# Kernel optimization log

Measured on AMD Instinct MI355X. Metric: run time of the kernel, lower is better.

Reference implementation:

```python
"""Hybrid decoder trunk, one inference step for two request groups sharing weights.

Each of the DEPTH layers is: x += W_o [GatedDeltaNet(h) ; ChunkGMLP(h)], h = RMSNorm(x)
(parallel head groups reading one combined input projection), then x += SqReLU-MLP(RMSNorm(x)).
A final RMSNorm closes the trunk.

Inputs:
  x_prompt    (BATCH, SEQ, D_MODEL)            new sequences, positions 0..SEQ-1
  x_sample    (DEC_BATCH, DEC_SEQ, D_MODEL)    new tokens at positions PAST_LEN..PAST_LEN+DEC_SEQ-1
  state_delta (DEPTH, DEC_BATCH, H_A, DK, DV)  gated-delta recurrent matrix per layer/head
  state_conv  (DEPTH, DEC_BATCH, CONV_W-1, QKV_DIM) last pre-conv q/k/v rows per layer
  weights (leading DEPTH axis where per-layer)
Outputs (tuple):
  y_prompt              (BATCH, SEQ, D_MODEL)
  y_sample              (DEC_BATCH, DEC_SEQ, D_MODEL)
  new_delta_prompt      (DEPTH, BATCH, H_A, DK, DV)
  new_conv_prompt       (DEPTH, BATCH, CONV_W-1, QKV_DIM)
  new_delta_sample      (DEPTH, DEC_BATCH, H_A, DK, DV)
  new_conv_sample       (DEPTH, DEC_BATCH, CONV_W-1, QKV_DIM)
  new_gmlp_v_sample     (DEPTH, DEC_BATCH, DEC_SEQ, W_B)  normalised v rows of the new gMLP chunk
"""
import math
import jax, jax.numpy as jnp
from jax import lax

D_MODEL = 1024
BATCH = 8
SEQ = 2048
DEPTH = 4
DEC_BATCH = 128
DEC_SEQ = 1

MIX_W = D_MODEL
H_A = D_MODEL // 256
DK = 128
DV = 128
W_A = H_A * DV
QKV_DIM = 2 * H_A * DK + H_A * DV
CONV_W = 4
DN_CHUNK = 64
W_B = MIX_W - W_A
H_B = 4
DH_B = W_B // H_B
GM_CHUNK = 128
D_FF = 4 * D_MODEL
OFF_G = QKV_DIM
OFF_A = OFF_G + W_A
OFF_B = OFF_A + H_A
OFF_U = OFF_B + H_A
OFF_V = OFF_U + W_B
PROJ_DIM = OFF_V + W_B
EPS = 1e-6


def rmsnorm(x, g):
    xf = x.astype(jnp.float32)
    y = xf * lax.rsqrt(jnp.mean(xf * xf, axis=-1, keepdims=True) + EPS)
    return (y * g.astype(jnp.float32)).astype(x.dtype)


def l2norm(x):
    return x * lax.rsqrt(jnp.sum(x * x, axis=-1, keepdims=True) + EPS)


def causal_conv(x, buf, w):
    L = x.shape[1]
    xp = jnp.concatenate([buf.astype(x.dtype), x], axis=1)
    y = xp[:, 0:L] * w[0]
    for j in range(1, CONV_W):
        y = y + xp[:, j:j + L] * w[j]
    return y, xp[:, L:]


def gated_delta_chunked(q, k, v, gdec, beta, S0):
    B, L, H, _ = q.shape
    C = DN_CHUNK
    N = L // C
    q = q.reshape(B, N, C, H, DK)
    k = k.reshape(B, N, C, H, DK)
    v = v.reshape(B, N, C, H, DV)
    beta = beta.reshape(B, N, C, H)
    gc = jnp.cumsum(gdec.reshape(B, N, C, H), axis=2)
    gct = jnp.swapaxes(gc, 2, 3)
    idx = jnp.arange(C)
    lower = idx[:, None] >= idx[None, :]
    strict = idx[:, None] > idx[None, :]
    diff = gct[..., :, None] - gct[..., None, :]
    decay = jnp.where(lower, jnp.exp(jnp.where(lower, diff, 0.0)), 0.0)
    k_beta = k * beta[..., None]
    v_beta = v * beta[..., None]
    kk = jnp.einsum('bnihd,bnjhd->bnhij', k_beta, k) * decay
    eye = jnp.eye(C, dtype=jnp.float32)
    A = eye + jnp.where(strict, kk, 0.0)
    T = lax.linalg.triangular_solve(A, jnp.broadcast_to(eye, A.shape), left_side=True,
                                    lower=True, unit_diagonal=True)
    u = jnp.einsum('bnhij,bnjhd->bnhid', T, v_beta)
    w = jnp.einsum('bnhij,bnjhd->bnhid', T, k_beta * jnp.exp(gc)[..., None])
    qk = jnp.einsum('bnihd,bnjhd->bnhij', q, k) * decay

    def step(S, inp):
        q_n, k_n, u_n, w_n, qk_n, g_n = inp
        v_new = u_n - jnp.einsum('bhid,bhde->bhie', w_n, S)
        o = (jnp.einsum('bihd,bhde->bhie', q_n, S) * jnp.exp(g_n)[..., None]
             + jnp.einsum('bhij,bhje->bhie', qk_n, v_new))
        g_last = g_n[..., -1]
        k_dec = k_n * jnp.swapaxes(jnp.exp(g_last[..., None] - g_n), 1, 2)[..., None]
        S = S * jnp.exp(g_last)[..., None, None] + jnp.einsum('bihd,bhie->bhde', k_dec, v_new)
        return S, o

    xs = (jnp.moveaxis(q, 1, 0), jnp.moveaxis(k, 1, 0), jnp.moveaxis(u, 1, 0),
          jnp.moveaxis(w, 1, 0), jnp.moveaxis(qk, 1, 0), jnp.moveaxis(gct, 1, 0))
    S, o = lax.scan(step, S0, xs)
    o = jnp.transpose(o, (1, 0, 3, 2, 4)).reshape(B, L, H, DV)
    return o, S


def gated_delta_recurrent(q, k, v, gdec, beta, S0):
    def step(S, inp):
        q_t, k_t, v_t, g_t, b_t = inp
        S = S * jnp.exp(g_t)[..., None, None]
        kv = jnp.einsum('bhd,bhde->bhe', k_t, S)
        delta = (v_t - kv) * b_t[..., None]
        S = S + jnp.einsum('bhd,bhe->bhde', k_t, delta)
        o = jnp.einsum('bhd,bhde->bhe', q_t, S)
        return S, o

    xs = (jnp.moveaxis(q, 1, 0), jnp.moveaxis(k, 1, 0), jnp.moveaxis(v, 1, 0),
          jnp.moveaxis(gdec, 1, 0), jnp.moveaxis(beta, 1, 0))
    S, o = lax.scan(step, S0, xs)
    return jnp.moveaxis(o, 0, 1), S


def spatial_gate(u, vb, w_s, b_s):
    B, L, _ = u.shape
    c = min(L, GM_CHUNK)
    idx = jnp.arange(c)
    wm = jnp.where(idx[:, None] >= idx[None, :], w_s[:, :c, :c], 0.0).astype(vb.dtype)
    vc = vb.reshape(B, L // c, c, H_B, DH_B)
    s = jnp.einsum('hij,bnjhd->bnihd', wm, vc) + jnp.swapaxes(b_s[:, :c], 0, 1)[:, :, None].astype(vb.dtype)
    return u * s.reshape(B, L, W_B)


def mixer(h, conv_buf, S0, w_in, conv_w, A_log, dt_bias, o_norm_g, v_norm_g, w_s, b_s, w_o, chunked):
    B, L, _ = h.shape
    p = h @ w_in
    qkv, new_buf = causal_conv(p[..., :QKV_DIM], conv_buf, conv_w)
    qkv = jax.nn.silu(qkv).astype(jnp.float32)
    q = l2norm(qkv[..., :H_A * DK].reshape(B, L, H_A, DK)) * (DK ** -0.5)
    k = l2norm(qkv[..., H_A * DK:2 * H_A * DK].reshape(B, L, H_A, DK))
    v = qkv[..., 2 * H_A * DK:].reshape(B, L, H_A, DV)
    a = p[..., OFF_A:OFF_B].astype(jnp.float32)
    bl = p[..., OFF_B:OFF_U].astype(jnp.float32)
    gdec = -jnp.exp(A_log.astype(jnp.float32)) * jax.nn.softplus(a + dt_bias.astype(jnp.float32))
    beta = jax.nn.sigmoid(bl)
    S0f = S0.astype(jnp.float32)
    if chunked:
        o, S = gated_delta_chunked(q, k, v, gdec, beta, S0f)
    else:
        o, S = gated_delta_recurrent(q, k, v, gdec, beta, S0f)
    gate = p[..., OFF_G:OFF_A].astype(jnp.float32).reshape(B, L, H_A, DV)
    o_a = (rmsnorm(o, o_norm_g) * jax.nn.silu(gate)).reshape(B, L, W_A).astype(h.dtype)
    u = p[..., OFF_U:OFF_V]
    vb = rmsnorm(p[..., OFF_V:], v_norm_g)
    o_b = spatial_gate(u, vb, w_s, b_s)
    y = jnp.concatenate([o_a, o_b], axis=-1) @ w_o
    return y, new_buf, S.astype(S0.dtype), vb


def ffn(h, w_up, w_down):
    return jnp.square(jax.nn.relu(h @ w_up)) @ w_down


def setup_inputs(seed: int = 0) -> dict:
    key = jax.random.key(seed)
    ks = jax.random.split(key, 20)
    f32 = jnp.float32

    def nrm(k, shape, scale):
        return jax.random.normal(k, shape, f32) * scale

    dt = jnp.exp(jax.random.uniform(ks[8], (DEPTH, H_A), f32, math.log(1e-3), math.log(1e-1)))
    return {
        'x_prompt': nrm(ks[0], (BATCH, SEQ, D_MODEL), 1.0),
        'x_sample': nrm(ks[1], (DEC_BATCH, DEC_SEQ, D_MODEL), 1.0),
        'state_delta': nrm(ks[2], (DEPTH, DEC_BATCH, H_A, DK, DV), 0.05),
        'state_conv': nrm(ks[3], (DEPTH, DEC_BATCH, CONV_W - 1, QKV_DIM), 1.0),
        'norm_mix_g': 1.0 + nrm(ks[4], (DEPTH, D_MODEL), 0.05),
        'w_in': nrm(ks[5], (DEPTH, D_MODEL, PROJ_DIM), D_MODEL ** -0.5),
        'conv_w': nrm(ks[6], (DEPTH, CONV_W, QKV_DIM), CONV_W ** -0.5),
        'A_log': jnp.log(jax.random.uniform(ks[7], (DEPTH, H_A), f32, 1.0, 16.0)),
        'dt_bias': dt + jnp.log(-jnp.expm1(-dt)),
        'o_norm_g': 1.0 + nrm(ks[9], (DEPTH, DV), 0.05),
        'v_norm_g': 1.0 + nrm(ks[10], (DEPTH, W_B), 0.05),
        'w_s': nrm(ks[11], (DEPTH, H_B, GM_CHUNK, GM_CHUNK), GM_CHUNK ** -0.5),
        'b_s': 1.0 + nrm(ks[12], (DEPTH, H_B, GM_CHUNK), 0.1),
        'w_o': nrm(ks[13], (DEPTH, MIX_W, D_MODEL), MIX_W ** -0.5),
        'norm_ffn_g': 1.0 + nrm(ks[14], (DEPTH, D_MODEL), 0.05),
        'w_up': nrm(ks[15], (DEPTH, D_MODEL, D_FF), D_MODEL ** -0.5),
        'w_down': nrm(ks[16], (DEPTH, D_FF, D_MODEL), D_FF ** -0.5),
        'norm_f_g': 1.0 + nrm(ks[17], (D_MODEL,), 0.05),
    }


def reference(x_prompt, x_sample, state_delta, state_conv, norm_mix_g, w_in, conv_w, A_log,
              dt_bias, o_norm_g, v_norm_g, w_s, b_s, w_o, norm_ffn_g, w_up, w_down, norm_f_g):
    xp, xs = x_prompt, x_sample
    conv0 = jnp.zeros((xp.shape[0], CONV_W - 1, QKV_DIM), xp.dtype)
    S0p = jnp.zeros((xp.shape[0], H_A, DK, DV), state_delta.dtype)
    dp_list, cp_list, ds_list, cs_list, vs_list = [], [], [], [], []
    for l in range(DEPTH):
        lp = (w_in[l], conv_w[l], A_log[l], dt_bias[l], o_norm_g[l], v_norm_g[l], w_s[l], b_s[l], w_o[l])
        yp, cp, Sp, _ = mixer(rmsnorm(xp, norm_mix_g[l]), conv0, S0p, *lp, chunked=True)
        ys, cs, Ss, vrows = mixer(rmsnorm(xs, norm_mix_g[l]), state_conv[l], state_delta[l], *lp, chunked=False)
        xp = xp + yp
        xs = xs + ys
        xp = xp + ffn(rmsnorm(xp, norm_ffn_g[l]), w_up[l], w_down[l])
        xs = xs + ffn(rmsnorm(xs, norm_ffn_g[l]), w_up[l], w_down[l])
        dp_list.append(Sp)
        cp_list.append(cp)
        ds_list.append(Ss)
        cs_list.append(cs)
        vs_list.append(vrows)
    y_prompt = rmsnorm(xp, norm_f_g)
    y_sample = rmsnorm(xs, norm_f_g)
    new_delta_prompt = jnp.stack(dp_list)
    new_conv_prompt = jnp.stack(cp_list)
    new_delta_sample = jnp.stack(ds_list)
    new_conv_sample = jnp.stack(cs_list)
    new_gmlp_v_sample = jnp.stack(vs_list)
    return (y_prompt, y_sample, new_delta_prompt, new_conv_prompt, new_delta_sample, new_conv_sample, new_gmlp_v_sample)
```

## Files before the change

### kernel.hip

```cpp
#include <hip/hip_runtime.h>
#include <hip/hip_cooperative_groups.h>
#include <cstdio>
namespace cg = cooperative_groups;

#define LAS __attribute__((address_space(3)))
#define DI __device__ __forceinline__
typedef unsigned short bf16_t;
typedef short bf16x8 __attribute__((ext_vector_type(8)));
typedef float f32x4 __attribute__((ext_vector_type(4)));
typedef float f32x2 __attribute__((ext_vector_type(2)));
typedef float f32x16 __attribute__((ext_vector_type(16)));
typedef unsigned u32x4 __attribute__((ext_vector_type(4)));
typedef unsigned u32x2 __attribute__((ext_vector_type(2)));
typedef __bf16 bf2_t __attribute__((ext_vector_type(2)));
typedef unsigned u32x8 __attribute__((ext_vector_type(8)));

#ifndef SUBSEL
#define SUBSEL -1
#endif
#define SUB(x) (SUBSEL < 0 || SUBSEL == (x))
#ifndef SUBSEL2
#define SUBSEL2 -1
#endif
#define SUB2(x) (SUBSEL2 < 0 || SUBSEL2 == (x))
// ... 139 lines not shown
            const char* a1 = cA + (size_t)(t + 1) * kstep;
            const char* a2 = last ? nA : cA + (size_t)(t + 2) * kstep; const char* b2 = last ? nB : cB + (size_t)(t + 2) * kstep;
            const char* a3 = a2 + kstep; const char* b3 = b2 + kstep;
            PG8_LDB(B0, 0, 0); PG8_SCHED; PG8_LDA(At, 0, 0); PG8_STAGE(PG8_SA(1, 1), a1 + hstep, voffA);
            PG8_WAIT_L(8); PG8_BAR; PG8_WAIT_L(0); PG8_MMA(0, 0, At, B0); PG8_BAR; PG8_SCHED;
            PG8_LDB(B1, 0, 1); PG8_STAGE(PG8_SB(0, 0), b2, voffB);
            PG8_BAR; PG8_WAIT_L(0); PG8_MMA(0, 1, At, B1); PG8_BAR;
            PG8_LDA(At, 0, 1); PG8_STAGE(PG8_SA(0, 0), a2, voffA);
            PG8_BAR; PG8_WAIT_L(0); PG8_MMA(1, 0, At, B0); PG8_BAR; PG8_SCHED;
            PG8_STAGE(PG8_SB(0, 1), b2 + hstep, voffB);
            PG8_WAIT_V(6); PG8_BAR; PG8_MMA(1, 1, At, B1); PG8_BAR;
            PG8_LDB(B0, 1, 0); PG8_SCHED; PG8_LDA(At, 1, 0); PG8_STAGE(PG8_SA(0, 1), a2 + hstep, voffA);
            PG8_WAIT_L(8); PG8_BAR; PG8_WAIT_L(0); PG8_MMA(0, 0, At, B0); PG8_BAR; PG8_SCHED;
            PG8_LDB(B1, 1, 1); PG8_STAGE(PG8_SB(1, 0), b3, voffB);
            PG8_BAR; PG8_WAIT_L(0); PG8_MMA(0, 1, At, B1); PG8_BAR;
            PG8_LDA(At, 1, 1); PG8_STAGE(PG8_SA(1, 0), a3, voffA);
            PG8_BAR; PG8_WAIT_L(0); PG8_MMA(1, 0, At, B0); PG8_BAR; PG8_SCHED;
            PG8_STAGE(PG8_SB(1, 1), b3 + hstep, voffB);
            PG8_WAIT_V(6); PG8_BAR; PG8_MMA(1, 1, At, B1); PG8_BAR;
        }
        E(acc, cur, wr, wc, fr, fq);
        if (!has_next) break;
#pragma unroll
        for (int a = 0; a < 2; ++a)
#pragma unroll
            for (int b = 0; b < 2; ++b)
#pragma unroll
                for (int m = 0; m < 4; ++m)
#pragma unroll
                    for (int n = 0; n < 2; ++n) acc[a][b][m][n] = (f32x4){0.f, 0.f, 0.f, 0.f};
        cur = nxt; cA = nA; cB = nB; ++ui;
    }
    PG8_WAIT_V(0);
    if (wr == 0) PG8_BAR;
    PG8_BAR;
#undef PG8_SA
#undef PG8_SB
#undef PG8_STAGE
#undef PG8_LDA
#undef PG8_LDB
#undef PG8_MMA
#undef PG8_WAIT_V
#undef PG8_WAIT_L
#undef PG8_BAR
#undef PG8_SCHED
}
struct EpiScaleBf16 {
    bf16_t* O; int ldc; const float* ssq; int act; float* vss; const float* og;
    DI void operator()(const f32x4 (&acc)[2][2][4][2], const Unit& u, int wr, int wc, int fr, int fq) const {
        const int row0 = u.pm * BM + wr * 64 + fr, col0 = u.pn * BM + wc * 32 + 8 * fq;
#pragma unroll
        for (int ai = 0; ai < 2; ++ai)
#pragma unroll
            for (int m = 0; m < 4; ++m) { const int row = row0 + ai * HALF + m * 16; const float rs = rsqrtf(ssq_sum(ssq + (size_t)row * 16) * (1.0f / DM) + EPS);
                bf16_t* rowp = O + (size_t)row * ldc + col0; float vs = 0.f;
#pragma unroll
                for (int bj = 0; bj < 2; ++bj) { f32x4 v0 = acc[ai][bj][m][0] * rs, v1 = acc[ai][bj][m][1] * rs;
                    if (act) {
#pragma unroll
                        for (int j = 0; j < 4; ++j) { const float a = fmaxf(v0[j], 0.f), b = fmaxf(v1[j], 0.f); v0[j] = a * a; v1[j] = b * b; } }
                    if (og != nullptr && (u.pn == 6 || u.pn == 7)) { const float* gp = og + ((col0 + bj * HALF) & 127); const f32x4 g0 = *(const f32x4*)gp, g1 = *(const f32x4*)(gp + 4);
#pragma unroll
                        for (int j = 0; j < 4; ++j) { v0[j] = silu_f(v0[j]) * g0[j]; v1[j] = silu_f(v1[j]) * g1[j]; } }
                    u32x4 w; w.x = pk2(v0[0], v0[1]); w.y = pk2(v0[2], v0[3]); w.z = pk2(v1[0], v1[1]); w.w = pk2(v1[2], v1[3]);
                    *(u32x4*)(rowp + bj * HALF) = w;
                    vs += (v0[0] * v0[0] + v0[1] * v0[1]) + (v0[2] * v0[2] + v0[3] * v0[3]) + (v1[0] * v1[0] + v1[1] * v1[1]) + (v1[2] * v1[2] + v1[3] * v1[3]); }
                if (vss != nullptr && u.pn >= 10) { { const int ln = fq * 16 + fr; vs += xlane(vs, ln ^ 16); vs += xlane(vs, ln ^ 32); } if (fq == 0) vss[(size_t)row * 8 + (u.pn - 10) * 4 + wc] = vs; } }
    }
};
struct EpiResid {
    bf16_t* xb; float* ssq;
    DI void operator()(const f32x4 (&acc)[2][2][4][2], const Unit& u, int wr, int wc, int fr, int fq) const {
        const int row0 = u.pm * BM + wr * 64 + fr, col0 = u.pn * BM + wc * 32 + 8 * fq;
#pragma unroll
        for (int ai = 0; ai < 2; ++ai)
#pragma unroll
            for (int m = 0; m < 4; ++m) { const int row = row0 + ai * HALF + m * 16; const size_t off = (size_t)row * DM + col0; float ss = 0.f;
#pragma unroll
                for (int bj = 0; bj < 2; ++bj) {
                    const u32x4 b = *(const u32x4*)(xb + off + bj * HALF);
                    const f32x4 o0 = (f32x4){bflo(b.x), bfhi(b.x), bflo(b.y), bfhi(b.y)} + acc[ai][bj][m][0], o1 = (f32x4){bflo(b.z), bfhi(b.z), bflo(b.w), bfhi(b.w)} + acc[ai][bj][m][1];
                    u32x4 w; w.x = pk2(o0[0], o0[1]); w.y = pk2(o0[2], o0[3]); w.z = pk2(o1[0], o1[1]); w.w = pk2(o1[2], o1[3]);
                    *(u32x4*)(xb + off + bj * HALF) = w;
                    ss += (o0[0] * o0[0] + o0[1] * o0[1]) + (o0[2] * o0[2] + o0[3] * o0[3]) + (o1[0] * o1[0] + o1[1] * o1[1]) + (o1[2] * o1[2] + o1[3] * o1[3]); }
                { const int ln = fq * 16 + fr; ss += xlane(ss, ln ^ 16); ss += xlane(ss, ln ^ 32); }
                if (fq == 0) ssq[(size_t)row * 16 + u.pn * 4 + wc] = ss;
                asm volatile("" ::: "memory"); }
    }
};
}

struct Args { const float* in[18]; float* out; unsigned char* ws; int ph_lo, ph_hi; };
struct Ctx {
    const float *x_prompt, *x_sample, *state_delta, *state_conv, *norm_mix_g, *w_in, *conv_w, *A_log, *dt_bias, *o_norm_g, *v_norm_g, *w_s, *b_s, *w_o, *norm_ffn_g, *w_up, *w_down, *norm_f_g;
    float* out; unsigned char* ws;
    int lane, wave, gw, ngw, bx, nb;
};
#define WSP(T, off) ((T*)(c.ws + (off)))

DI void transpose_item(const float* W, int K, int N, const float* kscale, bf16_t* WT, bf16_t* WAB, int mode, int item, int nblk, LAS float* scr, int lane) {
    const int kb = item / nblk, nb = item % nblk, k0 = 64 * kb, n0 = 64 * nb;
    const int c4 = lane & 15, rsub = lane >> 4;
    const bool cval = n0 + 4 * c4 + 3 < N;
#pragma unroll 4
    for (int kk = 0; kk < 64; kk += 4) { const int row = kk + rsub;
        f32x4 v = (f32x4){0.f, 0.f, 0.f, 0.f}; if (cval) { v = *(const f32x4*)(W + (size_t)(k0 + row) * N + n0 + 4 * c4); if (kscale) v = v * kscale[k0 + row]; }
        LAS float* p = scr + row * 65 + 4 * c4; p[0] = v.x; p[1] = v.y; p[2] = v.z; p[3] = v.w; }
    asm volatile("s_waitcnt lgkmcnt(0)" ::: "memory");
    const int kc = lane & 7;
#pragma unroll
    for (int it = 0; it < 8; ++it) { const int n = 8 * it + (lane >> 3), ns = n0 + n; const LAS float* s = scr + (8 * kc) * 65 + n;
        u32x4 o; o.x = pk2(s[0 * 65], s[1 * 65]); o.y = pk2(s[2 * 65], s[3 * 65]); o.z = pk2(s[4 * 65], s[5 * 65]); o.w = pk2(s[6 * 65], s[7 * 65]);
        if (ns < N) {
            bf16_t* rowp;
            if (mode == 0) rowp = WT + (size_t)ns * K;
            else rowp = ns < 2048 ? WT + (size_t)ns * K : (ns < 2056 ? WAB + (size_t)(ns - 2048) * K : WT + (size_t)(ns - 8) * K);
            *(u32x4*)(rowp + k0 + 8 * kc) = o; } }
    asm volatile("s_waitcnt lgkmcnt(0)" ::: "memory");
}
DI void phase_prologue(const Ctx& c, LAS unsigned char* lds) {
    LAS float* scr = (LAS float*)(lds + c.wave * 18432);
    constexpr int I_IN = 16 * 49, I_O = 16 * 16, I_UP = 16 * 64, I_DN = 64 * 16, I_L = I_IN + I_O + I_UP + I_DN;
    for (int it = c.gw; it < DEPTH * I_L; it += c.ngw) {
        const int l = it / I_L; int r = it % I_L;
        if (r < I_IN) { transpose_item(c.w_in + (size_t)l * DM * PROJ, DM, PROJ, c.norm_mix_g + l * DM, WSP(bf16_t, WS_WIN) + (size_t)l * NP * DM, WSP(bf16_t, WS_WAB) + (size_t)l * 16 * DM, 1, r, 49, scr, c.lane); continue; } r -= I_IN;
        if (r < I_O) { transpose_item(c.w_o + (size_t)l * DM * DM, DM, DM, nullptr, WSP(bf16_t, WS_WO) + (size_t)l * DM * DM, nullptr, 0, r, 16, scr, c.lane); continue; } r -= I_O;
        if (r < I_UP) { transpose_item(c.w_up + (size_t)l * DM * FF, DM, FF, c.norm_ffn_g + l * DM, WSP(bf16_t, WS_WUP) + (size_t)l * FF * DM, nullptr, 0, r, 64, scr, c.lane); continue; } r -= I_UP;
        transpose_item(c.w_down + (size_t)l * FF * DM, FF, DM, nullptr, WSP(bf16_t, WS_WDN) + (size_t)l * DM * FF, nullptr, 0, r, 16, scr, c.lane);
    }
    float* ssq = WSP(float, WS_SSQ);
    for (int m = c.gw; m < MP; m += c.ngw) {
        const f32x4* xr = (const f32x4*)(c.x_prompt + (size_t)m * DM) + c.lane; u32x2* o8 = (u32x2*)(WSP(bf16_t, WS_XB16) + (size_t)m * DM) + c.lane; float s = 0.f;
#pragma unroll
        for (int j = 0; j < 4; ++j) { const f32x4 v = xr[64 * j]; s += (v.x * v.x + v.y * v.y) + (v.z * v.z + v.w * v.w); u32x2 w; w.x = pk2(v.x, v.y); w.y = pk2(v.z, v.w); o8[64 * j] = w; }
        s = wave_sum(s, c.lane); if (c.lane < 16) ssq[(size_t)m * 16 + c.lane] = c.lane == 0 ? s : 0.f;
    }
    const int gt = c.gw * 64 + c.lane, ngt = c.ngw * 64;
    float* xs = WSP(float, WS_XS);
    for (int i = gt; i < SBATCH * DM; i += ngt) xs[i] = c.x_sample[i];
    bf16_t* wab = WSP(bf16_t, WS_WAB);
    for (int i = gt; i < DEPTH * 8 * DM; i += ngt) { const int l = i / (8 * DM), r = i % (8 * DM); wab[(size_t)l * 16 * DM + 8 * DM + r] = 0; }
    unsigned* wm = WSP(unsigned, WS_WM);
    for (int i = gt; i < DEPTH * 4 * 128 * 64; i += ngt) { const int e = 2 * i, ii = (e >> 7) & 127, jj = e & 127;
        const float a = ii >= jj ? c.w_s[e] : 0.f, b = ii >= jj + 1 ? c.w_s[e + 1] : 0.f; wm[i] = pk2(a, b); }
}

template <int NT, bool NORM, int EPI>
DI void sgemm_block(const Ctx& c, const float* A, int lda, int K, const bf16_t* Bt, int ncg, float* out, int ldo, LAS unsigned char* lds, const bf16_t* Bab) {
    int lane = c.lane; asm volatile("" : "+v"(lane));
    const int wave = c.wave, fr = lane & 15, fq = lane >> 4;
    LAS f32x4* red = (LAS f32x4*)lds;
    LAS float* ssr = (LAS float*)(lds + 8 * NT * 64 * 16);
    const int kw = K / 8, k0 = wave * kw;
    for (int u = c.bx; u < 8 * ncg; u += c.nb) {
        const int rt = u & 7, cg = u >> 3;
        const bool abg = (Bab != nullptr) && (cg == ncg - 1);
        const bf16_t* bp = (abg ? Bab : Bt + (size_t)cg * NT * 16 * K) + (size_t)fr * K + k0 + 8 * fq;
        const float* ap = A + (size_t)(rt * 16 + fr) * lda + k0 + 8 * fq;
        f32x4 acc[NT]; float ss = 0.f;
#pragma unroll
        for (int nt = 0; nt < NT; ++nt) acc[nt] = (f32x4){0.f, 0.f, 0.f, 0.f};
#pragma unroll 4
        for (int k = 0; k < kw; k += 32) {
            const f32x4 a0 = *(const f32x4*)(ap + k), a1 = *(const f32x4*)(ap + k + 4);
            if (NORM) ss += (a0.x * a0.x + a0.y * a0.y) + (a0.z * a0.z + a0.w * a0.w) + (a1.x * a1.x + a1.y * a1.y) + (a1.z * a1.z + a1.w * a1.w);
            u32x4 a; a.x = pk2(a0.x, a0.y); a.y = pk2(a0.z, a0.w); a.z = pk2(a1.x, a1.y); a.w = pk2(a1.z, a1.w);
#pragma unroll
            for (int nt = 0; nt < NT; ++nt) if (nt == 0 || !abg) { const bf16x8 bf = *(const bf16x8*)(bp + (size_t)nt * 16 * K + k); acc[nt] = MFMA16(as_bf(a), bf, acc[nt]); }
        }
        if (NORM) { ss += xlane(ss, lane ^ 16); ss += xlane(ss, lane ^ 32); if (fq == 0) ssr[wave * 16 + fr] = ss; }
#pragma unroll
        for (int nt = 0; nt < NT; ++nt) red[(wave * NT + nt) * 64 + lane] = acc[nt];
        __syncthreads();
        if (wave < NT && (wave == 0 || !abg)) {
            f32x4 t = red[wave * 64 + lane];
#pragma unroll
            for (int w = 1; w < 8; ++w) t += red[(w * NT + wave) * 64 + lane];
            const int col = (cg * NT + wave) * 16 + fr;
#pragma unroll
            for (int j = 0; j < 4; ++j) { const int rl = 4 * fq + j; float rs = 1.f;
                if (NORM) { float sq = 0.f;
#pragma unroll
// ... 95 lines not shown
#pragma unroll
            for (int e = 0; e < 8; ++e) ot[(8 * i + e) * 64] = (bf16_t)((e & 1) ? (w[e >> 1] >> 16) : (w[e >> 1] & 0xffffu)); } }
    if (s < 2) { bf16_t* o = (s == 0 ? WSP(bf16_t, WS_QN) : WSP(bf16_t, WS_KN)) + (size_t)tok0 * 512 + hh * 128 + piece * 8;
#pragma unroll
        for (int k = 0; k < 16; ++k) { const int row = 4 * k + (lane >> 4); *(u32x4*)(o + (size_t)row * 512) = *(const LAS u32x4*)(wl + (row + 3) * B0_STRIDE + piece * 16); } }
}
DI void b0_task_vb(const Ctx& c, int l, int b, int n, int hb, LAS unsigned char* wl) {
    int lane = c.lane; asm volatile("" : "+v"(lane));
    const int tok0 = b * SEQ + n * 64, piece = lane & 15;
    const bf16_t* P = WSP(bf16_t, WS_P) + (size_t)tok0 * NP + 2560 + hb * 128 + piece * 8;
#pragma unroll
    for (int k = 0; k < 16; ++k) { const int row = 4 * k + (lane >> 4); *(LAS u32x4*)(wl + row * B0_STRIDE + piece * 16) = *(const u32x4*)(P + (size_t)row * NP); }
    const float* vp = WSP(float, WS_VSS) + (size_t)(tok0 + lane) * 8; const f32x4 p0 = *(const f32x4*)vp, p1 = *(const f32x4*)(vp + 4);
    const float rs = rsqrtf((((p0.x + p0.y) + (p0.z + p0.w)) + ((p1.x + p1.y) + (p1.z + p1.w))) * (1.0f / 512.0f) + EPS);
    const float* vg = c.v_norm_g + l * 512 + hb * 128;
    bf16_t* vbt = WSP(bf16_t, WS_VBT) + ((size_t)((b * 16 + (n >> 1)) * 4 + hb) * 128) * 128 + (n & 1) * 64 + lane;
#pragma unroll 2
    for (int i = 0; i < 16; ++i) { const u32x4 v = *(const LAS u32x4*)(wl + lane * B0_STRIDE + i * 16);
#pragma unroll
        for (int e = 0; e < 8; ++e) { const float pv = (e & 1) ? bfhi(v[e >> 1]) : bflo(v[e >> 1]); vbt[(size_t)(8 * i + e) * 128] = f2bf(pv * rs * vg[8 * i + e]); } }
}
DI void b0_task_sample(const Ctx& c, int l, int bs) {
    const float* ps = WSP(float, WS_PS) + (size_t)bs * NPS;
    if (c.lane < 4) { const int hh = c.lane;
        WSP(float, WS_GS)[bs * 4 + hh] = -__expf(c.A_log[l * 4 + hh]) * softplus_f(ps[3072 + hh] + c.dt_bias[l * 4 + hh]);
        WSP(float, WS_BS)[bs * 4 + hh] = sigmoid_f(ps[3076 + hh]); }
    const float* sc = c.state_conv + (size_t)(l * SBATCH + bs) * 3 * QKV;
    const float* cw = c.conv_w + (size_t)l * 4 * QKV;
    float* ocs = c.out + O_CS + (size_t)(l * SBATCH + bs) * 3 * QKV;
    float* qkvs = WSP(float, WS_QS) + bs * 512;
#pragma unroll 1
    for (int sh = 0; sh < 12; ++sh) {
        float y[2];
#pragma unroll
        for (int t = 0; t < 2; ++t) { const int ch = sh * 128 + t * 64 + c.lane; const float s0 = sc[ch], s1 = sc[QKV + ch], s2 = sc[2 * QKV + ch], cur = ps[ch];
            ocs[ch] = s1; ocs[QKV + ch] = s2; ocs[2 * QKV + ch] = cur;
            y[t] = silu_f(s0 * cw[ch] + s1 * cw[QKV + ch] + s2 * cw[2 * QKV + ch] + cur * cw[3 * QKV + ch]); }
        float scale = 1.0f;
        if (sh < 8) { const float ssum = wave_sum(y[0] * y[0] + y[1] * y[1], c.lane); scale = rsqrtf(ssum + EPS) * (sh < 4 ? 0.08838834764831845f : 1.0f); }
        float* o = qkvs + (size_t)(sh >> 2) * SBATCH * 512 + (sh & 3) * 128;
        o[c.lane] = y[0] * scale; o[64 + c.lane] = y[1] * scale;
    }
    float pv[8]; float ss = 0.f;
#pragma unroll
    for (int i = 0; i < 8; ++i) { pv[i] = ps[2560 + c.lane + 64 * i]; ss += pv[i] * pv[i]; }
    ss = wave_sum(ss, c.lane); const float rs = rsqrtf(ss * (1.0f / 512.0f) + EPS);
    float* am = WSP(float, WS_AMIXS) + (size_t)bs * DM; float* ovs = c.out + O_VS + (size_t)(l * SBATCH + bs) * 512;
#pragma unroll
    for (int i = 0; i < 8; ++i) { const int ch = c.lane + 64 * i, hb = ch >> 7; const float vb = pv[i] * rs * c.v_norm_g[l * 512 + ch];
        ovs[ch] = vb; am[512 + ch] = ps[2048 + ch] * (c.w_s[(size_t)(l * 4 + hb) * 128 * 128] * vb + c.b_s[(l * 4 + hb) * 128]); }
}
DI void phase_b0(const Ctx& c, int l, LAS unsigned char* lds) {
    for (int ch = c.bx; ch < 256; ch += c.nb) b0_block_ab(c, l, ch, lds);
    constexpr int NPT = 256 * 16;
    LAS unsigned char* wl = lds + c.wave * B0_WAVE_LDS;
    for (int t = c.gw; t < NPT + SBATCH; t += c.ngw) {
        if (t >= NPT) { if (SUB(0)) b0_task_sample(c, l, t - NPT); continue; }
        const int chunk = t >> 4, k = t & 15, b = chunk >> 5, n = chunk & 31;
        if (k >= 12) { if (SUB(2)) b0_task_vb(c, l, b, n, k - 12, wl); }
        else { if (SUB(3)) b0_task_conv(c, l, b, n, k >> 2, k & 3, wl); }
    }
}

DI void b1_prep(const Ctx& c, int l, int unit, LAS unsigned char* wl, LAS float* sg, LAS float* sb) {
    int lane = c.lane; asm volatile("" : "+v"(lane));
    const int r = lane & 31, h = lane >> 5;
    const int n = unit & 31, bh = unit >> 5, hh = bh & 3, b = bh >> 2, tok0 = b * SEQ + n * 64;
    const float bt = WSP(float, WS_BETA)[(tok0 + lane) * 4 + hh];
    float gc = WSP(float, WS_G)[(tok0 + lane) * 4 + hh];
#pragma unroll
    for (int o = 1; o < 64; o <<= 1) { const float t = xlane(gc, lane - o); if (lane >= o) gc += t; }
    sg[lane] = gc; sb[lane] = bt;
    const float glast = __builtin_bit_cast(float, __builtin_amdgcn_readlane(__builtin_bit_cast(int, gc), 63));
    if (lane == 0) WSP(float, WS_EG)[unit] = __expf(glast);
    unsigned char* img = c.ws + WS_IMG + (size_t)unit * IMG_BYTES;
    const bf16_t* Kn = WSP(bf16_t, WS_KN) + (size_t)tok0 * 512 + hh * 128;
    const bf16_t* Qn = WSP(bf16_t, WS_QN) + (size_t)tok0 * 512 + hh * 128;
    const bf16_t* KnT = WSP(bf16_t, WS_KNT) + (size_t)unit * 128 * 64;
    const bf16_t* VT = WSP(bf16_t, WS_VT) + (size_t)unit * 128 * 64;
    LAS float* L = (LAS float*)wl;
    {
        bf16x8 Kf[2][8];
#pragma unroll
        for (int t = 0; t < 2; ++t)
#pragma unroll
            for (int ks = 0; ks < 8; ++ks) Kf[t][ks] = *(const bf16x8*)(Kn + (size_t)(32 * t + r) * 512 + 16 * ks + 8 * h);
#pragma unroll
        for (int tt = 0; tt < 3; ++tt) { const int mt = tt == 0 ? 0 : 1, nt = tt == 2 ? 1 : 0;
            f32x16 acc = zero16();
#pragma unroll
            for (int ks = 0; ks < 8; ++ks) acc = MFMA32(Kf[mt][ks], Kf[nt][ks], acc);
            const int j = 32 * nt + r; const float gj = sg[j];
#pragma unroll
            for (int g4 = 0; g4 < 4; ++g4) { const f32x4 gi4 = *(const LAS f32x4*)(sg + 32 * mt + 8 * g4 + 4 * h), bi4 = *(const LAS f32x4*)(sb + 32 * mt + 8 * g4 + 4 * h);
#pragma unroll
                for (int q = 0; q < 4; ++q) { const int i = 32 * mt + 8 * g4 + 4 * h + q; const float arg = i > j ? gi4[q] - gj : 0.f;
                    L[i * 64 + j] = i > j ? acc[4 * g4 + q] * bi4[q] * __expf(arg) : 0.f; } } }
#pragma unroll
        for (int mt = 0; mt < 2; ++mt) {
            bf16x8 Qf[8];
#pragma unroll
            for (int ks = 0; ks < 8; ++ks) Qf[ks] = *(const bf16x8*)(Qn + (size_t)(32 * mt + r) * 512 + 16 * ks + 8 * h);
            const int i = 32 * mt + r; const float gi = sg[i];
#pragma unroll
            for (int mp = 0; mp <= mt; ++mp) {
                f32x16 acc = zero16();
#pragma unroll
                for (int ks = 0; ks < 8; ++ks) acc = MFMA32(Kf[mp][ks], Qf[ks], acc);
#pragma unroll
                for (int g4 = 0; g4 < 4; ++g4) { const f32x4 gj4 = *(const LAS f32x4*)(sg + 32 * mp + 8 * g4 + 4 * h);
#pragma unroll
                    for (int q = 0; q < 4; ++q) { const int j = 32 * mp + 8 * g4 + 4 * h + q; const float arg = i >= j ? gi - gj4[q] : 0.f;
                        acc[4 * g4 + q] = i >= j ? acc[4 * g4 + q] * __expf(arg) : 0.f; } }
// ... 69 lines not shown
        }
    }
    asm volatile("" ::: "memory");
#pragma unroll
    for (int mt = 0; mt < 2; ++mt) { const float ei = __expf(sg[32 * mt + r]);
#pragma unroll
        for (int dt = 0; dt < 4; ++dt)
#pragma unroll
            for (int s = 0; s < 2; ++s) { const bf16_t* qp = Qn + (size_t)(32 * mt + r) * 512 + 32 * dt + 16 * s + 4 * h;
                const u32x2 p0 = *(const u32x2*)qp, p1 = *(const u32x2*)(qp + 8);
                u32x4 w; w.x = pk2(bflo(p0.x) * ei, bfhi(p0.x) * ei); w.y = pk2(bflo(p0.y) * ei, bfhi(p0.y) * ei); w.z = pk2(bflo(p1.x) * ei, bfhi(p1.x) * ei); w.w = pk2(bflo(p1.y) * ei, bfhi(p1.y) * ei);
                *(u32x4*)(img + 16384 + ((mt * 4 + dt) * 2 + s) * 1024 + lane * 16) = w; } }
#pragma unroll
    for (int mp = 0; mp < 2; ++mp)
#pragma unroll
        for (int s = 0; s < 2; ++s) { const f32x4 ga = *(const LAS f32x4*)(sg + 32 * mp + 16 * s + 4 * h), gb = *(const LAS f32x4*)(sg + 32 * mp + 16 * s + 8 + 4 * h);
            float sc[8];
#pragma unroll
            for (int q = 0; q < 4; ++q) { sc[q] = __expf(glast - ga[q]); sc[4 + q] = __expf(glast - gb[q]); }
#pragma unroll
            for (int dt = 0; dt < 4; ++dt) { const bf16_t* kp = KnT + (size_t)(32 * dt + r) * 64 + 32 * mp + 16 * s + 4 * h;
                const u32x2 p0 = *(const u32x2*)kp, p1 = *(const u32x2*)(kp + 8);
                u32x4 w; w.x = pk2(bflo(p0.x) * sc[0], bfhi(p0.x) * sc[1]); w.y = pk2(bflo(p0.y) * sc[2], bfhi(p0.y) * sc[3]); w.z = pk2(bflo(p1.x) * sc[4], bfhi(p1.x) * sc[5]); w.w = pk2(bflo(p1.y) * sc[6], bfhi(p1.y) * sc[7]);
                *(u32x4*)(img + 32768 + ((dt * 2 + mp) * 2 + s) * 1024 + lane * 16) = w; } }
}
DI void b1_gmlp(const Ctx& c, int l, int unit) {
    int lane = c.lane; asm volatile("" : "+v"(lane));
    const int r = lane & 31, h = lane >> 5;
    const int hb = unit & 3, cc = (unit >> 2) & 15, b = unit >> 6, tokc0 = b * SEQ + cc * 128;
    const bf16_t* A = WSP(bf16_t, WS_VBT) + (size_t)unit * 128 * 128;
    const bf16_t* B = WSP(bf16_t, WS_WM) + (size_t)(l * 4 + hb) * 128 * 128;
    const bf16_t* P = WSP(bf16_t, WS_P); bf16_t* AM = WSP(bf16_t, WS_AMIX);
#pragma unroll
    for (int nt = 0; nt < 4; ++nt) {
        f32x16 acc[4];
#pragma unroll
        for (int mt = 0; mt < 4; ++mt) acc[mt] = zero16();
#pragma unroll
        for (int ks = 0; ks < 2 * (nt + 1); ++ks) { const bf16x8 bf = *(const bf16x8*)(B + (size_t)(32 * nt + r) * 128 + 16 * ks + 8 * h);
#pragma unroll
            for (int mt = 0; mt < 4; ++mt) { const bf16x8 af = *(const bf16x8*)(A + (size_t)(32 * mt + r) * 128 + 16 * ks + 8 * h); acc[mt] = MFMA32(af, bf, acc[mt]); } }
        const int tok = tokc0 + 32 * nt + r; const float bsi = c.b_s[(l * 4 + hb) * 128 + 32 * nt + r];
#pragma unroll
        for (int mt = 0; mt < 4; ++mt)
#pragma unroll
            for (int g4 = 0; g4 < 4; ++g4) { const int dch0 = 32 * mt + 8 * g4 + 4 * h;
                const u32x2 u4 = *(const u32x2*)(P + (size_t)tok * NP + 2048 + hb * 128 + dch0);
                u32x2 w; w.x = pk2(bflo(u4.x) * (acc[mt][4 * g4] + bsi), bfhi(u4.x) * (acc[mt][4 * g4 + 1] + bsi)); w.y = pk2(bflo(u4.y) * (acc[mt][4 * g4 + 2] + bsi), bfhi(u4.y) * (acc[mt][4 * g4 + 3] + bsi));
                *(u32x2*)(AM + (size_t)tok * DM + 512 + hb * 128 + dch0) = w; }
    }
}
DI void phase_b1(const Ctx& c, int l, LAS unsigned char* lds) {
    LAS unsigned char* wl = lds + c.wave * 16384; LAS float* sg = (LAS float*)(lds + 131072 + c.wave * 512); LAS float* sb = sg + 64;
    for (int t = c.gw; t < 1024 + 512; t += c.ngw) {
        if (t < 1024) { if (SUB(0)) b1_prep(c, l, t, wl, sg, sb); } else { if (SUB(1)) b1_gmlp(c, l, t - 1024); }
    }
}

constexpr int OB_STRIDE = 136;
constexpr int IMG_LDS = 57344;
constexpr int LDS_OBUF = 2 * IMG_LDS, OBUF_BYTES = 64 * OB_STRIDE * 2;
static_assert(LDS_OBUF + 2 * OBUF_BYTES <= LDS_BYTES, "scan LDS");
DI void scan_post(const Ctx& c, int l, int b, int hh, int n, const LAS bf16_t* ob, int lid, const u32x4 (&gt4)[4]) {
    const int i = lid >> 2, q = lid & 3, tok = b * SEQ + n * 64 + i;
    u32x4 ov[4]; float ss = 0.f;
#pragma unroll
    for (int x = 0; x < 4; ++x) { ov[x] = *(const LAS u32x4*)(ob + i * OB_STRIDE + 32 * q + 8 * x);
#pragma unroll
        for (int e = 0; e < 4; ++e) { const float a = bflo(ov[x][e]), bq = bfhi(ov[x][e]); ss += a * a + bq * bq; } }
    ss += xlane(ss, (lid & 63) ^ 1); ss += xlane(ss, (lid & 63) ^ 2);
    const float rs = rsqrtf(ss * (1.0f / 128.0f) + EPS);
    bf16_t* op = WSP(bf16_t, WS_AMIX) + (size_t)tok * DM + hh * 128 + 32 * q;
#pragma unroll
    for (int x = 0; x < 4; ++x) { u32x4 w;
#pragma unroll
        for (int e = 0; e < 4; ++e) w[e] = pk2(bflo(ov[x][e]) * rs * bflo(gt4[x][e]), bfhi(ov[x][e]) * rs * bfhi(gt4[x][e]));
        *(u32x4*)(op + 8 * x) = w; }
}
DI void scan_loader_step(const Ctx& c, int l, int b, int hh, int n, LAS unsigned char* lds, const unsigned char* img0, const bf16_t* gbase, int lw, int lane, int lid, u32x4 (&regs)[14], u32x4 (&gt)[4]) {
    u32x4 gcur[4];
#pragma unroll
    for (int x = 0; x < 4; ++x) gcur[x] = gt[x];
#pragma unroll
    for (int x = 0; x < 4; ++x) gt[x] = *(const u32x4*)(gbase + (size_t)n * 64 * NP + 8 * x);
    const unsigned voff = (unsigned)(lw * 14336 + lane * 16);
    if (n + 1 < 32) { LAS unsigned char* dst = lds + ((n + 1) & 1) * IMG_LDS + voff;
#pragma unroll
        for (int i = 0; i < 14; ++i) *(LAS u32x4*)(dst + i * 1024) = regs[i]; }
    if (n + 3 < 32) { const unsigned char* src = img0 + (size_t)(n + 3) * IMG_BYTES;
#pragma unroll
        for (int i = 0; i < 14; ++i) regs[i] = *(const u32x4*)(src + voff + i * 1024); }
    if (n >= 1) scan_post(c, l, b, hh, n - 1, (const LAS bf16_t*)(lds + LDS_OBUF + ((n - 1) & 1) * OBUF_BYTES), lid, gcur);
    __syncthreads();
}
DI void scan_consumer_step(int n, LAS unsigned char* lds, f32x16 (&S)[4], u32x2 (&ucur)[8], float& egc, const bf16_t* uimg0, const float* egp, int lane, int ws, int r, int h) {
    const LAS unsigned char* buf = lds + (n & 1) * IMG_LDS + lane * 16;
    f32x16 av[2], ao[2]; ao[0] = zero16(); ao[1] = zero16();
#pragma unroll
    for (int mt = 0; mt < 2; ++mt)
#pragma unroll
        for (int g4 = 0; g4 < 4; ++g4) { const u32x2 w = ucur[mt * 4 + g4]; av[mt][4 * g4] = bflo(w.x); av[mt][4 * g4 + 1] = bfhi(w.x); av[mt][4 * g4 + 2] = bflo(w.y); av[mt][4 * g4 + 3] = bfhi(w.y); }
    const float eg = egc;
    if (n + 2 < 32) { const bf16_t* up = uimg0 + (size_t)(n + 2) * 8192;
#pragma unroll
        for (int x = 0; x < 8; ++x) ucur[x] = *(const u32x2*)(up + x * 256);
        egc = egp[n + 2]; }
    {
        bf16x8 fg[2][4];
#pragma unroll
        for (int mt = 0; mt < 2; ++mt) { fg[0][mt] = *(const LAS bf16x8*)(buf + (mt * 8) * 1024); fg[0][2 + mt] = *(const LAS bf16x8*)(buf + 16384 + (mt * 8) * 1024); }
// ... 74 lines not shown
        const bf16_t* uimg0 = WSP(bf16_t, WS_UIMG) + (size_t)bh * 32 * 8192 + (size_t)ws * 2 * 4 * 256 + lane * 4;
        const float* egp = WSP(float, WS_EG) + bh * 32;
        u32x2 u0[8], u1[8];
#pragma unroll
        for (int x = 0; x < 8; ++x) { u0[x] = *(const u32x2*)(uimg0 + x * 256); u1[x] = *(const u32x2*)(uimg0 + 8192 + x * 256); }
        float eg0 = egp[0], eg1 = egp[1];
        __syncthreads();
        for (int n = 0; n < 32; n += 2) {
            scan_consumer_step(n, lds, S, u0, eg0, uimg0, egp, lane, ws, r, h);
            scan_consumer_step(n + 1, lds, S, u1, eg1, uimg0, egp, lane, ws, r, h);
        }
        const char* od = (const char*)(c.out + O_DP + (size_t)(l * 32 + bh) * 128 * 128);
        unsigned voff = (unsigned)((4 * h) * 128 + 32 * ws + r) * 4u;
        asm volatile("" : "+v"(voff));
#pragma unroll
        for (int dt = 0; dt < 4; ++dt)
#pragma unroll
            for (int reg = 0; reg < 16; ++reg) *(float*)(od + (32 * dt + (reg & 3) + 8 * (reg >> 2)) * 512 + voff) = S[dt][reg];
    }
}
DI float rdlane(float v, int l) { return __builtin_bit_cast(float, __builtin_amdgcn_readlane(__builtin_bit_cast(int, v), l)); }
DI void sample_recurrent(const Ctx& c, int l, int unit) {
    int lane = c.lane; asm volatile("" : "+v"(lane));
    const int bs = unit >> 2, hh = unit & 3, e2 = 2 * lane;
    const float* S0 = c.state_delta + (size_t)((l * SBATCH + bs) * 4 + hh) * 128 * 128 + e2;
    float* S1 = c.out + O_DS + (size_t)((l * SBATCH + bs) * 4 + hh) * 128 * 128 + e2;
    const float* q = WSP(float, WS_QS) + bs * 512 + hh * 128; const float* k = WSP(float, WS_KS) + bs * 512 + hh * 128; const float* v = WSP(float, WS_VS) + bs * 512 + hh * 128;
    const float eg = __expf(WSP(float, WS_GS)[bs * 4 + hh]), beta = WSP(float, WS_BS)[bs * 4 + hh];
    const float k0 = k[lane], k1 = k[64 + lane], q0 = q[lane], q1 = q[64 + lane];
    f32x2 kv = {0.f, 0.f};
#pragma unroll
    for (int d0 = 0; d0 < 128; d0 += 32) { f32x2 sv[32];
#pragma unroll
        for (int j = 0; j < 32; ++j) sv[j] = *(const f32x2*)(S0 + (d0 + j) * 128);
#pragma unroll
        for (int j = 0; j < 32; ++j) { const int dd = d0 + j; kv += sv[j] * rdlane(dd < 64 ? k0 : k1, dd & 63); } }
    const f32x2 v2 = *(const f32x2*)(v + e2);
    const f32x2 delta = (v2 - kv * eg) * beta;
    f32x2 oo = {0.f, 0.f};
#pragma unroll
    for (int d0 = 0; d0 < 128; d0 += 32) { f32x2 sv[32];
#pragma unroll
        for (int j = 0; j < 32; ++j) sv[j] = *(const f32x2*)(S0 + (d0 + j) * 128);
#pragma unroll
        for (int j = 0; j < 32; ++j) { const int dd = d0 + j; const f32x2 sn = sv[j] * eg + delta * rdlane(dd < 64 ? k0 : k1, dd & 63); oo += sn * rdlane(dd < 64 ? q0 : q1, dd & 63); *(f32x2*)(S1 + dd * 128) = sn; } }
    const float ss = wave_sum(oo.x * oo.x + oo.y * oo.y, lane); const float rs = rsqrtf(ss * (1.0f / 128.0f) + EPS);
    const float* ps = WSP(float, WS_PS) + (size_t)bs * NPS + 1536 + hh * 128 + e2; float* am = WSP(float, WS_AMIXS) + (size_t)bs * DM + hh * 128 + e2;
    const float* og = c.o_norm_g + l * 128 + e2;
    am[0] = oo.x * rs * og[0] * silu_f(ps[0]); am[1] = oo.y * rs * og[1] * silu_f(ps[1]);
}
DI void phase_scan(const Ctx& c, int l, LAS unsigned char* lds) {
    if (c.bx < 32) { if (SUB(0)) scan_block(c, l, c.bx, lds); return; }
    const int w0 = (c.bx - 32) * 8 + c.wave, nw = (c.nb - 32) * 8;
    for (int u = w0; u < SBATCH * 4; u += nw) { if (SUB(1)) sample_recurrent(c, l, u); }
}

DI void phase_final(const Ctx& c) {
    const f32x4* gr = (const f32x4*)c.norm_f_g + c.lane;
    for (int m = c.gw; m < MP + SBATCH; m += c.ngw) {
        f32x4 v[4]; float s = 0.f;
        if (m < MP) { const u32x2* xr = (const u32x2*)(WSP(bf16_t, WS_XB16) + (size_t)m * DM) + c.lane;
#pragma unroll
            for (int j = 0; j < 4; ++j) { const u32x2 w = xr[64 * j]; v[j] = (f32x4){bflo(w.x), bfhi(w.x), bflo(w.y), bfhi(w.y)}; } }
        else { const f32x4* xr = (const f32x4*)(WSP(float, WS_XS) + (size_t)(m - MP) * DM) + c.lane;
#pragma unroll
            for (int j = 0; j < 4; ++j) v[j] = xr[64 * j]; }
        float* dst = m < MP ? c.out + O_YP + (size_t)m * DM : c.out + O_YS + (size_t)(m - MP) * DM;
#pragma unroll
        for (int j = 0; j < 4; ++j) s += (v[j].x * v[j].x + v[j].y * v[j].y) + (v[j].z * v[j].z + v[j].w * v[j].w);
        const float rs = rsqrtf(wave_sum(s, c.lane) * (1.0f / DM) + EPS);
#pragma unroll
        for (int j = 0; j < 4; ++j) ((f32x4*)dst + c.lane)[64 * j] = v[j] * rs * gr[64 * j];
    }
}

#define XB_TMO      128
#define XB_XCNT(j)  (256  + 64 * (j))
#define XB_XSUB(j)  (1280 + 64 * (j))
#define XB_XGEN(j)  (2304 + 64 * (j))
#define XB_TOP      3328
#define XB_TOPGEN   3392
#define XCD_BAR_WORDS 3456
#define XB_SPIN_CAP (1u << 18)

__device__ __forceinline__ unsigned xb_ld(unsigned* p)              { return __hip_atomic_load(p, __ATOMIC_RELAXED, __HIP_MEMORY_SCOPE_AGENT); }
__device__ __forceinline__ unsigned xb_add(unsigned* p, unsigned v) { return __hip_atomic_fetch_add(p, v, __ATOMIC_RELAXED, __HIP_MEMORY_SCOPE_AGENT); }
__device__ __forceinline__ unsigned xb_xcc_id() { return (unsigned)__builtin_amdgcn_s_getreg((3 << 11) | 20) & 0xFu; }
#define XB_SPIN(cond, bar) do { unsigned _sp = 0; while (cond) { __builtin_amdgcn_s_sleep(8); \
    if ((++_sp & 255u) == 0u) { if (xb_ld(&(bar)[XB_TMO])) break; if (_sp > XB_SPIN_CAP) { atomicAdd(&(bar)[XB_TMO], 1u); break; } } } } while (0)

struct XcdBarrier {
    unsigned* bar; unsigned x;
    volatile LAS unsigned* st;
};

__device__ __forceinline__ XcdBarrier xcd_barrier_post(unsigned* bar, volatile LAS unsigned* st) {
    XcdBarrier b; b.bar = bar; b.x = xb_xcc_id(); b.st = st;
    if (threadIdx.x == 0) (void)xb_add(&bar[XB_XCNT(b.x)], 1u);
    return b;
}
__device__ __forceinline__ void xcd_barrier_complete(unsigned* bar, unsigned x, unsigned& nloc, unsigned& nx) {
    const unsigned G = gridDim.x * gridDim.y * gridDim.z;
    unsigned sum, cnt, mine, sp = 0u;
    for (;;) {
        sum = 0u; cnt = 0u; mine = 0u;
#pragma unroll
        for (unsigned j = 0; j < 16; ++j) { const unsigned c = xb_ld(&bar[XB_XCNT(j)]); sum += c; cnt += (c > 0u) ? 1u : 0u; mine = (j == x) ? c : mine; }
// ... 111 lines not shown
```

Baseline: 3.115 ms.

## Move gMLP branch and next-layer weight conversion into scan phase idle blocks

The gMLP v-prep and chunk-gMLP tasks move out of phases b0/b1 and run on the blocks beyond the 32 scan blocks during the scan phase. Those same blocks also convert the next layer's weights, and the prologue now converts only layer 0. The goal is to overlap independent work with the latency-bound scan and shorten the b0/b1 phases. The epilogue row-norm also switches from a per-lane 16-entry ssq sum to a vector load plus a cross-lane reduction. The risk is that the scan-phase blocks become the critical path, and it relies on LDS regions for b0_task_vb not clashing with the scan's use of LDS.

Measured after the change: 3.050 ms. 1.02x faster.

```diff
diff --git a/kernel.hip b/kernel.hip
--- a/kernel.hip
+++ b/kernel.hip
@@ -215,7 +215,9 @@
 #pragma unroll
         for (int ai = 0; ai < 2; ++ai)
 #pragma unroll
-            for (int m = 0; m < 4; ++m) { const int row = row0 + ai * HALF + m * 16; const float rs = rsqrtf(ssq_sum(ssq + (size_t)row * 16) * (1.0f / DM) + EPS);
+            for (int m = 0; m < 4; ++m) { const int row = row0 + ai * HALF + m * 16;
+                float rq; { const f32x4 p4 = *(const f32x4*)(ssq + (size_t)row * 16 + 4 * fq); rq = (p4.x + p4.y) + (p4.z + p4.w); const int ln = fq * 16 + fr; rq += xlane(rq, ln ^ 16); rq += xlane(rq, ln ^ 32); }
+                const float rs = rsqrtf(rq * (1.0f / DM) + EPS);
                 bf16_t* rowp = O + (size_t)row * ldc + col0; float vs = 0.f;
 #pragma unroll
                 for (int bj = 0; bj < 2; ++bj) { f32x4 v0 = acc[ai][bj][m][0] * rs, v1 = acc[ai][bj][m][1] * rs;
@@ -281,16 +283,19 @@
             *(u32x4*)(rowp + k0 + 8 * kc) = o; } }
     asm volatile("s_waitcnt lgkmcnt(0)" ::: "memory");
 }
-DI void phase_prologue(const Ctx& c, LAS unsigned char* lds) {
+DI void convert_layer_weights(const Ctx& c, int l, int w0, int nw, LAS unsigned char* lds) {
     LAS float* scr = (LAS float*)(lds + c.wave * 18432);
     constexpr int I_IN = 16 * 49, I_O = 16 * 16, I_UP = 16 * 64, I_DN = 64 * 16, I_L = I_IN + I_O + I_UP + I_DN;
-    for (int it = c.gw; it < DEPTH * I_L; it += c.ngw) {
-        const int l = it / I_L; int r = it % I_L;
+    for (int it = w0; it < I_L; it += nw) {
+        int r = it;
         if (r < I_IN) { transpose_item(c.w_in + (size_t)l * DM * PROJ, DM, PROJ, c.norm_mix_g + l * DM, WSP(bf16_t, WS_WIN) + (size_t)l * NP * DM, WSP(bf16_t, WS_WAB) + (size_t)l * 16 * DM, 1, r, 49, scr, c.lane); continue; } r -= I_IN;
         if (r < I_O) { transpose_item(c.w_o + (size_t)l * DM * DM, DM, DM, nullptr, WSP(bf16_t, WS_WO) + (size_t)l * DM * DM, nullptr, 0, r, 16, scr, c.lane); continue; } r -= I_O;
         if (r < I_UP) { transpose_item(c.w_up + (size_t)l * DM * FF, DM, FF, c.norm_ffn_g + l * DM, WSP(bf16_t, WS_WUP) + (size_t)l * FF * DM, nullptr, 0, r, 64, scr, c.lane); continue; } r -= I_UP;
         transpose_item(c.w_down + (size_t)l * FF * DM, FF, DM, nullptr, WSP(bf16_t, WS_WDN) + (size_t)l * DM * FF, nullptr, 0, r, 16, scr, c.lane);
     }
+}
+DI void phase_prologue(const Ctx& c, LAS unsigned char* lds) {
+    convert_layer_weights(c, 0, c.gw, c.ngw, lds);
     float* ssq = WSP(float, WS_SSQ);
     for (int m = c.gw; m < MP; m += c.ngw) {
         const f32x4* xr = (const f32x4*)(c.x_prompt + (size_t)m * DM) + c.lane; u32x2* o8 = (u32x2*)(WSP(bf16_t, WS_XB16) + (size_t)m * DM) + c.lane; float s = 0.f;
@@ -492,13 +497,12 @@
 }
 DI void phase_b0(const Ctx& c, int l, LAS unsigned char* lds) {
     for (int ch = c.bx; ch < 256; ch += c.nb) b0_block_ab(c, l, ch, lds);
-    constexpr int NPT = 256 * 16;
+    constexpr int NPT = 256 * 12;
     LAS unsigned char* wl = lds + c.wave * B0_WAVE_LDS;
     for (int t = c.gw; t < NPT + SBATCH; t += c.ngw) {
         if (t >= NPT) { if (SUB(0)) b0_task_sample(c, l, t - NPT); continue; }
-        const int chunk = t >> 4, k = t & 15, b = chunk >> 5, n = chunk & 31;
-        if (k >= 12) { if (SUB(2)) b0_task_vb(c, l, b, n, k - 12, wl); }
-        else { if (SUB(3)) b0_task_conv(c, l, b, n, k >> 2, k & 3, wl); }
+        const int chunk = t / 12, k = t % 12, b = chunk >> 5, n = chunk & 31;
+        if (SUB(3)) b0_task_conv(c, l, b, n, k >> 2, k & 3, wl);
     }
 }
 
@@ -674,10 +678,11 @@
 }
 DI void phase_b1(const Ctx& c, int l, LAS unsigned char* lds) {
     LAS unsigned char* wl = lds + c.wave * 16384; LAS float* sg = (LAS float*)(lds + 131072 + c.wave * 512); LAS float* sb = sg + 64;
-    for (int t = c.gw; t < 1024 + 512; t += c.ngw) {
-        if (t < 1024) { if (SUB(0)) b1_prep(c, l, t, wl, sg, sb); } else { if (SUB(1)) b1_gmlp(c, l, t - 1024); }
-    }
-}
+    for (int t = c.gw; t < 1024; t += c.ngw) {
+        if (SUB(0)) b1_prep(c, l, t, wl, sg, sb);
+    }
+}
+
 
 constexpr int OB_STRIDE = 136;
 constexpr int IMG_LDS = 57344;
@@ -858,7 +863,16 @@
 DI void phase_scan(const Ctx& c, int l, LAS unsigned char* lds) {
     if (c.bx < 32) { if (SUB(0)) scan_block(c, l, c.bx, lds); return; }
     const int w0 = (c.bx - 32) * 8 + c.wave, nw = (c.nb - 32) * 8;
-    for (int u = w0; u < SBATCH * 4; u += nw) { if (SUB(1)) sample_recurrent(c, l, u); }
+    LAS unsigned char* wl = lds + c.wave * B0_WAVE_LDS;
+    for (int u = w0; u < SBATCH * 4 + 512; u += nw) {
+        if (u < SBATCH * 4) { if (SUB(1)) sample_recurrent(c, l, u); continue; }
+        const int g = u - SBATCH * 4, hb = g & 3, cc = (g >> 2) & 15, b = g >> 6;
+        b0_task_vb(c, l, b, 2 * cc, hb, wl); b0_task_vb(c, l, b, 2 * cc + 1, hb, wl);
+        asm volatile("s_waitcnt vmcnt(0)" ::: "memory");
+        b1_gmlp(c, l, g);
+    }
+    if (l + 1 < DEPTH) convert_layer_weights(c, l + 1, w0, nw, lds);
+
 }
 
 DI void phase_final(const Ctx& c) {
```
